# Kernel optimization log

Measured on AMD Instinct MI355X. Metric: run time of the kernel, lower is better.

Reference implementation:

```python
import math, functools
import jax, jax.numpy as jnp
from jax import lax
import numpy as np

D_MODEL = 2048
BATCH = 2
SEQ = 4096
DEPTH = 4
DEC_BATCH = 8
DEC_SEQ = 4
PAST_LEN = 16384

D_FF = 5504
EPS = 1e-6
N_BRANCH = 4
CONV_WIDTH = 3
W_CONV = 512
ATTN_GROUPS = ((128, 1), (512, 4), (2048, 16))
HEADS_PER_GROUP = 4
ATTN_HEAD_DIM = 64
N_ATTN_HEADS = HEADS_PER_GROUP * len(ATTN_GROUPS)
W_ATTN = N_ATTN_HEADS * ATTN_HEAD_DIM
ATTN_OUT = HEADS_PER_GROUP * ATTN_HEAD_DIM
GLA_HEADS = 4
GLA_DK = 64
GLA_DV = 128
GLA_LOW_RANK = 16
GLA_TAU = 16.0
GLA_CHUNK = 64
POOL_WINDOWS = (2, 4, 8, 16)
POOL_GROUP = 128
W_POOL = POOL_GROUP * len(POOL_WINDOWS)
POOL_HIST = max(POOL_WINDOWS) - 1
IN_SIZES = (W_CONV, W_CONV, W_CONV, W_ATTN, W_ATTN, W_ATTN,
            GLA_HEADS * GLA_DK, GLA_HEADS * GLA_DK, GLA_HEADS * GLA_DV, GLA_HEADS * GLA_DV,
            GLA_LOW_RANK, W_POOL, N_BRANCH * D_MODEL)
N_IN = sum(IN_SIZES)


def rmsnorm(x, g):
    xf = x.astype(jnp.float32)
    xf = xf * lax.rsqrt(jnp.mean(xf * xf, axis=-1, keepdims=True) + EPS)
    return xf.astype(x.dtype) * g


def swiglu(x, w_gate, w_up, w_down):
    return (jax.nn.silu(x @ w_gate) * (x @ w_up)) @ w_down


def alibi_slopes():
    i = jnp.arange(1, N_ATTN_HEADS + 1, dtype=jnp.float32)
    return jnp.exp2(-8.0 * i / N_ATTN_HEADS)


def short_conv(u, buf, w):
    T = u.shape[1]
    ext = jnp.concatenate([buf.astype(u.dtype), u], axis=1)
    z = ext[:, 0:T] * w[0]
    for i in range(1, CONV_WIDTH):
        z = z + ext[:, i:i + T] * w[i]
    return z, ext[:, T:]


def pool_mix(u, buf, pos0, w_grp, scale):
    B, T, _ = u.shape
    G = len(POOL_WINDOWS)
    ext = jnp.concatenate([buf.astype(u.dtype), u], axis=1)
    cs = jnp.cumsum(ext.astype(jnp.float32), axis=1)
    cs = jnp.pad(cs, ((0, 0), (1, 0), (0, 0))).reshape(B, POOL_HIST + T + 1, G, POOL_GROUP)
    pos = (pos0 + jnp.arange(T)).astype(jnp.float32)
    hi = cs[:, POOL_HIST + 1:]
    means = []
    for g, w in enumerate(POOL_WINDOWS):
        lo = cs[:, POOL_HIST + 1 - w: POOL_HIST + 1 - w + T, g]
        cnt = jnp.minimum(float(w), pos + 1.0)
        means.append((hi[:, :, g] - lo) / cnt[None, :, None])
    d = jnp.stack(means, axis=2) - u.reshape(B, T, G, POOL_GROUP).astype(jnp.float32)
    y = jnp.einsum('btgc,gcd->btgd', d.astype(u.dtype), w_grp).reshape(B, T, W_POOL) * scale
    return y, ext[:, T:]


def dilated_attn_prompt(q, k, v, slopes, window, dil):
    B, S, H, E = q.shape
    nk = window // dil
    M = S // dil
    nb = -(-M // nk)
    Mp = nb * nk

    def sub(a):
        a = a.reshape(B, M, dil, H, E).transpose(0, 2, 1, 3, 4)
        a = jnp.pad(a, ((0, 0), (0, 0), (0, Mp - M), (0, 0), (0, 0)))
        return a.reshape(B, dil, nb, nk, H, E)

    def with_prev(a):
        prev = jnp.pad(a, ((0, 0), (0, 0), (1, 0), (0, 0), (0, 0), (0, 0)))[:, :, :-1]
        return jnp.concatenate([prev, a], axis=3)

    qb = sub(q)
    kb = with_prev(sub(k))
    vb = with_prev(sub(v))
    s = jnp.einsum('brnqhe,brnkhe->brnhqk', qb, kb).astype(jnp.float32) / math.sqrt(E)
    qi = jnp.arange(nk)[:, None]
    ki = jnp.arange(2 * nk)[None, :]
    dist = qi - ki + nk
    key_sub = jnp.arange(nb)[:, None, None] * nk + ki[None] - nk
    valid = (dist >= 0) & (dist <= nk) & (key_sub >= 0)
    s = s - slopes[:, None, None] * (dist * dil).astype(jnp.float32)
    s = jnp.where(valid[:, None], s, -jnp.inf)
    m = jnp.max(s, axis=-1, keepdims=True)
    p = jnp.exp(s - m)
    l = jnp.sum(p, axis=-1, keepdims=True)
    o = jnp.einsum('brnhqk,brnkhe->brnhqe', p, vb.astype(jnp.float32)) / l
    lse = (m + jnp.log(l))[..., 0]

    def unsub(a):
        a = jnp.moveaxis(a, 3, 4)
        a = a.reshape((B, dil, Mp) + a.shape[4:])[:, :, :M]
        return jnp.moveaxis(a, 1, 2).reshape((B, S) + a.shape[3:])

    return unsub(o), unsub(lse)


def dilated_attn_sample(q, k_all, v_all, slopes, window, dil):
    B, T, H, E = q.shape
    L = k_all.shape[1] - T
    nk = window // dil
    steps = jnp.arange(nk + 1)
    idx = L + jnp.arange(T)[:, None] - steps[None, :] * dil
    valid = idx >= 0
    idx = jnp.maximum(idx, 0)
    kk = k_all[:, idx]
    vv = v_all[:, idx]
    s = jnp.einsum('bthe,btkhe->bthk', q, kk).astype(jnp.float32) / math.sqrt(E)
    s = s - slopes[:, None] * (steps * dil).astype(jnp.float32)[None, :]
    s = jnp.where(valid[:, None, :], s, -jnp.inf)
    m = jnp.max(s, axis=-1, keepdims=True)
    p = jnp.exp(s - m)
    l = jnp.sum(p, axis=-1, keepdims=True)
    o = jnp.einsum('bthk,btkhe->bthe', p, vv.astype(jnp.float32)) / l
    lse = (m + jnp.log(l))[..., 0]
    return o, lse


def merge_groups(outs, lses):
    w = jax.nn.softmax(jnp.stack(lses, 0), axis=0)
    o = jnp.sum(w[..., None] * jnp.stack(outs, 0), axis=0)
    return o.reshape(o.shape[:2] + (-1,))


def attend_prompt(q, k, v, slopes):
    outs, lses, bufs = [], [], []
    for g, (window, dil) in enumerate(ATTN_GROUPS):
        hs = slice(g * HEADS_PER_GROUP, (g + 1) * HEADS_PER_GROUP)
        o, lse = dilated_attn_prompt(q[:, :, hs], k[:, :, hs], v[:, :, hs], slopes[hs], window, dil)
        outs.append(o)
        lses.append(lse)
        n_keep = min(window, q.shape[1])
        bufs.append(jnp.stack([k[:, -n_keep:, hs], v[:, -n_keep:, hs]], axis=2))
    return merge_groups(outs, lses).astype(q.dtype), bufs


def attend_sample(q, k, v, slopes, caches):
    outs, lses, bufs = [], [], []
    for g, (window, dil) in enumerate(ATTN_GROUPS):
        hs = slice(g * HEADS_PER_GROUP, (g + 1) * HEADS_PER_GROUP)
        buf = caches[g]
        L = buf.shape[1]
        k_all = jnp.concatenate([buf[:, :, 0].astype(k.dtype), k[:, :, hs]], axis=1)
        v_all = jnp.concatenate([buf[:, :, 1].astype(v.dtype), v[:, :, hs]], axis=1)
        o, lse = dilated_attn_sample(q[:, :, hs], k_all, v_all, slopes[hs], window, dil)
        outs.append(o)
        lses.append(lse)
        bufs.append(jnp.stack([k_all[:, -L:], v_all[:, -L:]], axis=2))
    return merge_groups(outs, lses).astype(q.dtype), bufs


def gla_chunked(q, k, v, log_a, S0):
    B, T, H, K = q.shape
    V = v.shape[-1]
    C = min(GLA_CHUNK, T)
    n = -(-T // C)
    Tp = n * C

    def blocks(a):
        a = jnp.pad(a.astype(jnp.float32), ((0, 0), (0, Tp - T), (0, 0), (0, 0)))
        return a.reshape(B, n, C, H, a.shape[-1]).transpose(1, 0, 3, 2, 4)

    qf, kf, vf = blocks(q), blocks(k), blocks(v)
    b = jnp.cumsum(blocks(log_a), axis=3)
    b_last = b[:, :, :, -1:]
    q_t = qf * jnp.exp(b)
    k_t = kf * jnp.exp(-b)
    k_end = kf * jnp.exp(b_last - b)
    mask = jnp.tril(jnp.ones((C, C), dtype=bool))
    A = jnp.where(mask, jnp.einsum('nbhtk,nbhsk->nbhts', q_t, k_t), 0.0)
    o_intra = jnp.einsum('nbhts,nbhsv->nbhtv', A, vf)
    dS = jnp.einsum('nbhsk,nbhsv->nbhkv', k_end, vf)
    decay = jnp.exp(b_last[:, :, :, 0])

    def step(S, inp):
        dec, d = inp
        return dec[..., None] * S + d, S

    S_fin, S_prev = lax.scan(step, S0.astype(jnp.float32), (decay, dS))
    o = o_intra + jnp.einsum('nbhtk,nbhkv->nbhtv', q_t, S_prev)
    o = o.transpose(1, 0, 3, 2, 4).reshape(B, Tp, H, V)[:, :T]
    return o.astype(q.dtype), S_fin.astype(S0.dtype)


def token_mix(xn, p, conv_buf, pool_buf, gla_state, pos0, attend):
    B, T, _ = xn.shape
    split_at = np.cumsum(IN_SIZES)[:-1].tolist()
    (c_b, c_c, c_h, a_q, a_k, a_v, g_q, g_k, g_v, g_r, g_lr, pool_in, gate_in) = jnp.split(
        xn @ p['w_in'], split_at, axis=-1)
    z, conv_new = short_conv(c_c * c_h, conv_buf, p['conv_w'])
    y_a = c_b * z
    hd = (B, T, N_ATTN_HEADS, ATTN_HEAD_DIM)
    q = rmsnorm(a_q.reshape(hd), p['q_gain'])
    k = rmsnorm(a_k.reshape(hd), p['k_gain'])
    y_b, win_new = attend(q, k, a_v.reshape(hd))
    gq = g_q.reshape(B, T, GLA_HEADS, GLA_DK) * (GLA_DK ** -0.5)
    gk = g_k.reshape(B, T, GLA_HEADS, GLA_DK)
    gv = g_v.reshape(B, T, GLA_HEADS, GLA_DV)
    log_a = jax.nn.log_sigmoid((g_lr @ p['gla_w_a2'] + p['gla_b_a']).astype(jnp.float32)) / GLA_TAU
    o, gla_new = gla_chunked(gq, gk, gv, log_a.reshape(B, T, GLA_HEADS, GLA_DK), gla_state)
    y_c = rmsnorm(o, p['gla_norm']).reshape(B, T, GLA_HEADS * GLA_DV) * jax.nn.silu(g_r)
    y_d, pool_new = pool_mix(pool_in, pool_buf, pos0, p['pool_w'], p['pool_scale'])
    gates = jax.nn.sigmoid(gate_in.reshape(B, T, N_BRANCH, D_MODEL))
    merged = (gates[:, :, 0] * (y_a @ p['up_a']) + gates[:, :, 1] * (y_b @ p['up_b'])
              + gates[:, :, 2] * (y_c @ p['up_c']) + gates[:, :, 3] * (y_d @ p['up_d']))
    return merged @ p['w_out'], (conv_new, win_new, gla_new, pool_new)


def decoder_layer(x, p, conv_buf, pool_buf, gla_state, pos0, attend):
    x = x + 0.5 * swiglu(rmsnorm(x, p['n_ff1']), p['ff1_gate'], p['ff1_up'], p['ff1_down'])
    mix, new_state = token_mix(rmsnorm(x, p['n_mix']), p, conv_buf, pool_buf, gla_state, pos0, attend)
    x = x + mix
    x = x + 0.5 * swiglu(rmsnorm(x, p['n_ff2']), p['ff2_gate'], p['ff2_up'], p['ff2_down'])
    return x, new_state


def setup_inputs(seed: int = 0) -> dict:
    key = jax.random.key(seed)
    keys = iter(jax.random.split(key, 40))

    def nrm(shape, scale=1.0):
        return jax.random.normal(next(keys), shape, jnp.float32) * scale

    def gain(shape):
        return 1.0 + 0.02 * jax.random.normal(next(keys), shape, jnp.float32)

    d = {}
    d['x_prompt'] = nrm((BATCH, SEQ, D_MODEL))
    d['x_sample'] = nrm((DEC_BATCH, DEC_SEQ, D_MODEL))
    d['state_conv'] = nrm((DEPTH, DEC_BATCH, CONV_WIDTH - 1, W_CONV))
    for window, _ in ATTN_GROUPS:
        d['cache_w%d_kv' % window] = nrm((DEPTH, DEC_BATCH, min(window, PAST_LEN), 2, HEADS_PER_GROUP, ATTN_HEAD_DIM))
    d['state_gla'] = nrm((DEPTH, DEC_BATCH, GLA_HEADS, GLA_DK, GLA_DV))
# ... rest of the reference not shown
```

## Files before the change

kernel.hip:

```cpp
#include <hip/hip_runtime.h>
#include <cstdio>
#include <cstdint>
#include <cstring>
#ifndef PROBE_DUP
#define PROBE_DUP 0
#endif
namespace pg8 {
#define PG8_LAS __attribute__((address_space(3)))
typedef unsigned short bf16_t;
typedef short bf16x8 __attribute__((ext_vector_type(8)));
typedef float f32x4 __attribute__((ext_vector_type(4)));
typedef unsigned u32x4 __attribute__((ext_vector_type(4)));
constexpr int BM = 256, BK = 64, HALF = 128, HTB = HALF * BK * 2  , STAGE_BYTES = 8 * HTB, NXCD = 8, WGM = 8;

__host__ __device__ __forceinline__ int lds_byte(int r, int c) { const int st = (r >> 4) * 2 + (c >> 5), rr = r & 15, cc = c & 31, ob = rr * 64 + cc * 2; return st * 1024 + (ob ^ (((ob >> 9) & 1) << 5)); }
__host__ __device__ __forceinline__ void stage_rc(int b, int& R, int& C) { const int st = b / 1024, sb = b % 1024, swz = sb ^ (((sb >> 9) & 1) << 5); R = (st >> 1) * 16 + swz / 64; C = (st & 1) * 32 + (swz % 64) / 2; }
__host__ __device__ __forceinline__ int perm32(int rho) { const int n = rho >> 4, i = rho & 15; return 8 * (i >> 2) + 4 * n + (i & 3); }

struct Unit { int pm, pn, ri; };
struct Gemm { const bf16_t* A; const bf16_t* Bt; int M, N, K; };

struct StaticOrder {
    int nM, nN, nwg, G, c, rep;
    __host__ __device__ void init(int M, int N, int G_, int c_, int rep_ = 1) { nM = M / BM; nN = N / BM; nwg = nM * nN; G = G_; c = c_; rep = rep_; }
    __host__ __device__ bool next(int i, Unit& u) const {
        const long L = (long)i * G + c; if (L >= (long)rep * nwg) return false;
        int wgid = (int)(L % nwg);
#if (PROBE_DUP >> 15) & 1
        if (L >= nwg) wgid = 0;
#endif
        { const int q = nwg / NXCD, r = nwg % NXCD, xcd = wgid % NXCD, off = wgid / NXCD; wgid = (xcd < r ? xcd * (q + 1) : r * (q + 1) + (xcd - r) * q) + off; }
        const int nig = WGM * nN, gid = wgid / nig, fm = gid * WGM, gsz = (nM - fm) < WGM ? (nM - fm) : WGM;
        u.pm = fm + ((wgid % nig) % gsz); u.pn = (wgid % nig) / gsz; u.ri = (int)(L / nwg); return true;
    }
    __device__ __forceinline__ void a_ready(const Unit&) const {}
    __device__ __forceinline__ void done(const Unit&) const {}
};

template <class Epi, class Sched, bool ALIGN_EPI = false, bool SP2 = false>
__device__ __forceinline__ void gemm_phase(PG8_LAS unsigned char* lds, const Gemm g, const Sched S, const Epi E, const int tid) {
    const int wid = __builtin_amdgcn_readfirstlane(tid >> 6), lane = tid & 63, wr = wid >> 2, wc = wid & 3, fr = lane & 15, fq = lane >> 4;
    const int K = g.K, nt = K / BK;
    unsigned voffA[2], voffB[2];
#pragma unroll
    for (int i = 0; i < 2; ++i) { int R, C; stage_rc(tid * 16 + i * 8192, R, C); const int Rb = Epi::PERM ? ((R & ~31) + perm32(R & 31)) : R;
        voffA[i] = (unsigned)(R * K + C) * 2u; voffB[i] = (unsigned)(tid * 16 + i * 8192); (void)Rb; }
    const size_t kstep = (size_t)(BK * 2);
    const size_t hstep = (size_t)HALF * K * 2;
    const size_t tstep = 2 * hstep;
    const size_t kstepB = 32768, hstepB = 16384, tstepB = (size_t)nt * 32768;
    const unsigned ldsw = (unsigned)wid * 1024u;
    const int aoff = lds_byte(wr * 64 + fr, fq * 8), boff = lds_byte(wc * 32 + fr, fq * 8);
#define PG8_SA(b, h) (((b) * 2 + (h)) * HTB)
#define PG8_SB(b, h) ((4 + (b) * 2 + (h)) * HTB)
#define PG8_STAGE(bufoff, gbase, voff) do { _Pragma("unroll") for (int _i = 0; _i < 2; ++_i) \
        __builtin_amdgcn_global_load_lds((const unsigned*)((const char*)(gbase) + (voff)[_i]), (PG8_LAS unsigned*)(lds + (bufoff) + ldsw + _i * 8192), 16, 0, 0); } while (0)
#define PG8_LDA(dst, b, h) do { _Pragma("unroll") for (int m = 0; m < 4; ++m) _Pragma("unroll") for (int k = 0; k < 2; ++k) dst[m][k] = *(const PG8_LAS bf16x8*)(lds + PG8_SA(b, h) + aoff + m * 2048 + k * 1024); } while (0)
#define PG8_LDB(dst, b, h) do { _Pragma("unroll") for (int n = 0; n < 2; ++n) _Pragma("unroll") for (int k = 0; k < 2; ++k) dst[n][k] = *(const PG8_LAS bf16x8*)(lds + PG8_SB(b, h) + boff + n * 2048 + k * 1024); } while (0)
#define PG8_MMA(ai, bj, At, Bt) do { __builtin_amdgcn_s_setprio(1); _Pragma("unroll") for (int m = 0; m < 4; ++m) _Pragma("unroll") for (int n = 0; n < 2; ++n) _Pragma("unroll") for (int k = 0; k < 2; ++k) \
        acc[ai][bj][m][n] = __builtin_amdgcn_mfma_f32_16x16x32_bf16(Bt[n][k], At[m][k], acc[ai][bj][m][n], 0, 0, 0); __builtin_amdgcn_s_setprio(0); } while (0)
#define PG8_WAIT_V(n) asm volatile("s_waitcnt vmcnt(" #n ")" ::: "memory")
#define PG8_WAIT_L(n) asm volatile("s_waitcnt lgkmcnt(" #n ")" ::: "memory")
#define PG8_BAR __builtin_amdgcn_s_barrier()
#define PG8_SCHED __builtin_amdgcn_sched_barrier(0)
    Unit cur, nxt; int ui = 0;
    if (!S.next(0, cur)) return;
    f32x4 acc[2][2][4][2];
#pragma unroll
    for (int a = 0; a < 2; ++a)
#pragma unroll
        for (int b = 0; b < 2; ++b)
#pragma unroll
            for (int m = 0; m < 4; ++m)
#pragma unroll
                for (int n = 0; n < 2; ++n) acc[a][b][m][n] = (f32x4){0.f, 0.f, 0.f, 0.f};
    bf16x8 At[4][2], B0[2][2], B1[2][2];
    const char* cA = (const char*)g.A + (size_t)cur.pm * tstep; const char* cB = (const char*)g.Bt + (size_t)cur.pn * tstepB;
    S.a_ready(cur);
    if constexpr (SP2) {
        PG8_STAGE(PG8_SB(0, 0), cB, voffB); PG8_STAGE(PG8_SB(0, 1), cB + hstepB, voffB); PG8_STAGE(PG8_SA(0, 0), cA, voffA); PG8_STAGE(PG8_SA(0, 1), cA + hstep, voffA);
        if (wr == 1) PG8_BAR;
        PG8_WAIT_V(2); PG8_BAR;
// ... 284 lines not shown
#else
#define EPI_ST(ptr, val) (*(ptr) = (val))
#endif
typedef _Float16 h16x4 __attribute__((ext_vector_type(4)));
typedef _Float16 h16x8 __attribute__((ext_vector_type(8)));
constexpr size_t RAT_STRIDE = (size_t)MPAD * DM;

template <bool SK> __device__ __forceinline__ void scale_rows_rstd(AccRef acc, const unsigned long long* ss, int row0) {
#pragma unroll
    for (int ai = 0; ai < (SK ? 1 : 2); ++ai)
#pragma unroll
        for (int m = 0; m < (SK ? 2 : 4); ++m) {
            const float r = rsqrtf((float)ss[row0 + ai * 128 + m * 16] * (1.0f / (SS_FIX * DM)) + EPS);
#pragma unroll
            for (int bj = 0; bj < 2; ++bj)
#pragma unroll
                for (int n = 0; n < 2; ++n) acc[ai][bj][m][n] *= r;
        }
}

struct EpiSwiGLU {
    static constexpr bool PERM = false, AFTER_DRAIN = false, HAS_MID = false;
    unsigned char* ws; int nid;
    __device__ __forceinline__ void operator()(AccRef acc, const pg8::Unit& u, int wr, int wc, int fr, int fq) const { run<false>(acc, u, wr, wc, fr, fq); }
    template <bool SK> __device__ __forceinline__ void run(AccRef acc, const pg8::Unit& u, int wr, int wc, int fr_, int fq_) const {
        int fr = fr_, fq = fq_; asm volatile("" : "+v"(fr), "+v"(fq));
        bf16* H = (bf16*)(ws + WS_H);
        const int row0 = u.pm * 256 + wr * 64 + fr, col0 = u.pn * 128 + wc * 32 + 8 * fq;
        scale_rows_rstd<SK>(acc, (const unsigned long long*)(ws + WS_CTL + CTL_SS) + (size_t)nid * MPAD, row0);
#pragma unroll
        for (int ai = 0; ai < (SK ? 1 : 2); ++ai)
#pragma unroll
            for (int m = 0; m < (SK ? 2 : 4); ++m) {
                bf16* p = H + (size_t)(row0 + ai * 128 + m * 16) * DFF + col0;
                f32x4 h0, h1;
#pragma unroll
                for (int j = 0; j < 4; ++j) { h0[j] = siluf_(acc[ai][0][m][0][j]) * acc[ai][1][m][0][j]; h1[j] = siluf_(acc[ai][0][m][1][j]) * acc[ai][1][m][1][j]; }
                EPI_ST((u32x4*)p, pk8(h0, h1));
            }
    }
};

struct EpiResid {
    static constexpr bool PERM = false, AFTER_DRAIN = false, HAS_MID = false;
    unsigned char* ws; LAS unsigned char* lds; float scale; int fin; int nid;
    __device__ __forceinline__ void operator()(AccRef acc, const pg8::Unit& u, int wr, int wc, int fr, int fq) const { run<false>(acc, u, wr, wc, fr, fq); }
    template <bool SK> __device__ __forceinline__ void run(AccRef acc, const pg8::Unit& u, int wr, int wc, int fr_, int fq_) const {
        int fr = fr_, fq = fq_; asm volatile("" : "+v"(fr), "+v"(fq));
        bf16* XB = (bf16*)(ws + WS_XN);
        unsigned long long* ssp = (unsigned long long*)(ws + WS_CTL + CTL_SS) + (size_t)(nid < 0 ? 0 : nid) * MPAD;
        float* out = fin ? (float*)ldp(lds, PT_OUT) : nullptr;
        const float scale = (u.ri == 0) ? this->scale : 0.f; const int nid = (u.ri == 0) ? this->nid : -1;
        const int row0 = u.pm * 256 + wr * 64 + fr, col0 = u.pn * 256 + wc * 32 + 8 * fq;
#pragma unroll
        for (int ai = 0; ai < (SK ? 1 : 2); ++ai)
#pragma unroll
            for (int m = 0; m < (SK ? 2 : 4); ++m) {
                const int row = row0 + ai * 128 + m * 16;
                bf16* xr = XB + (size_t)row * DM + col0;
                float sq = 0.f;
#pragma unroll
                for (int bj = 0; bj < 2; ++bj) {
                    float xo[8]; unpk8(*(const u32x4*)(xr + bj * 128), xo);
                    f32x4 v0, v1;
#pragma unroll
                    for (int j = 0; j < 4; ++j) { v0[j] = xo[j] + scale * acc[ai][bj][m][0][j]; v1[j] = xo[4 + j] + scale * acc[ai][bj][m][1][j]; }
                    if (out != nullptr && row < MR) { float* o = out + (size_t)row * DM + col0 + bj * 128; *(f32x4*)o = v0; *(f32x4*)(o + 4) = v1; }
                    const u32x4 w = pk8(v0, v1);
                    EPI_ST((u32x4*)(xr + bj * 128), w);
                    float xn[8]; unpk8(w, xn);
#pragma unroll
                    for (int j = 0; j < 8; ++j) sq += xn[j] * xn[j];
                }
                { const int ln = fq * 16 + fr; sq += shx(sq, 16, ln); sq += shx(sq, 32, ln); }
                if (nid >= 0 && fq == 0) atomicAdd(ssp + row, (unsigned long long)(sq * SS_FIX + 0.5f));
            }
    }
};

struct EpiMergeCat {
    static constexpr bool PERM = false, AFTER_DRAIN = false, HAS_MID = true;
    unsigned char* ws;
    __device__ __forceinline__ void apply(f32x4 (&acc)[2][2][4][2], const pg8::Unit& u, int s, int wr, int wc, int fr_, int fq_) const {
        int fr = fr_, fq = fq_; asm volatile("" : "+v"(fr), "+v"(fq));
        const _Float16* R = (const _Float16*)(ws + WS_GATE) + (size_t)s * RAT_STRIDE;
        const int row0 = u.pm * 256 + wr * 64 + fr, col0 = u.pn * 256 + wc * 32 + 8 * fq;
        h16x8 r[2][4][2];
#pragma unroll
        for (int ai = 0; ai < 2; ++ai)
#pragma unroll
            for (int m = 0; m < 4; ++m)
#pragma unroll
                for (int bj = 0; bj < 2; ++bj) r[ai][m][bj] = *(const h16x8*)(R + (size_t)(row0 + ai * 128 + m * 16) * DM + col0 + bj * 128);
#pragma unroll
        for (int ai = 0; ai < 2; ++ai)
#pragma unroll
            for (int m = 0; m < 4; ++m)
#pragma unroll
                for (int bj = 0; bj < 2; ++bj)
#pragma unroll
                    for (int j = 0; j < 4; ++j) { acc[ai][bj][m][0][j] *= (float)r[ai][m][bj][j]; acc[ai][bj][m][1][j] *= (float)r[ai][m][bj][4 + j]; }
    }
    __device__ __forceinline__ void mid(f32x4 (&acc)[2][2][4][2], const pg8::Unit& u, int t, int wr, int wc, int fr, int fq) const {
        apply(acc, u, (t == 8) ? 0 : (t == 12 ? 1 : 2), wr, wc, fr, fq);
    }
    __device__ __forceinline__ void operator()(AccRef acc, const pg8::Unit& u, int wr, int wc, int fr_, int fq_) const {
        apply(acc, u, 3, wr, wc, fr_, fq_);
        int fr = fr_, fq = fq_; asm volatile("" : "+v"(fr), "+v"(fq));
        bf16* MRG = (bf16*)(ws + WS_MRG);
        const int row0 = u.pm * 256 + wr * 64 + fr, col0 = u.pn * 256 + wc * 32 + 8 * fq;
#pragma unroll
        for (int ai = 0; ai < 2; ++ai)
#pragma unroll
            for (int m = 0; m < 4; ++m)
#pragma unroll
                for (int bj = 0; bj < 2; ++bj) EPI_ST((u32x4*)(MRG + (size_t)(row0 + ai * 128 + m * 16) * DM + col0 + bj * 128), pk8(acc[ai][bj][m][0], acc[ai][bj][m][1]));
    }
};
template <int MODE>
struct EpiMergeS {
    static constexpr bool PERM = false, AFTER_DRAIN = false, HAS_MID = false;
    unsigned char* ws; int br;
    template <bool SK> __device__ __forceinline__ void run(AccRef acc, const pg8::Unit& u, int wr, int wc, int fr, int fq) const {
        float* P = (float*)(ws + WS_PM); bf16* MRG = (bf16*)(ws + WS_MRG);
        const int row0 = u.pm * 256 + wr * 64 + fr, col0 = u.pn * 256 + wc * 32 + 8 * fq;
#pragma unroll
        for (int m = 0; m < 2; ++m) {
            const int row = row0 + m * 16;
#pragma unroll
            for (int bj = 0; bj < 2; ++bj) {
                const int c = col0 + bj * 128;
                float g[8];
                { const _Float16* R = (const _Float16*)(ws + WS_GATE) + (size_t)row * DM + c;
                  const h16x8 r3 = *(const h16x8*)(R + 3 * RAT_STRIDE);
#pragma unroll
                  for (int j = 0; j < 8; ++j) g[j] = (float)r3[j];
#pragma unroll
                  for (int s = 2; s >= 0; --s) if (s >= br) { const h16x8 rs = *(const h16x8*)(R + (size_t)s * RAT_STRIDE);
#pragma unroll
                      for (int j = 0; j < 8; ++j) g[j] *= (float)rs[j]; } }
                f32x4 v0, v1;
#pragma unroll
                for (int j = 0; j < 4; ++j) { v0[j] = g[j] * acc[0][bj][m][0][j]; v1[j] = g[4 + j] * acc[0][bj][m][1][j]; }
                float* pp = P + (size_t)(row - MP) * DM + c;
                if (MODE != 0) { v0 += *(const f32x4*)pp; v1 += *(const f32x4*)(pp + 4); }
                if (MODE == 2) *(u32x4*)(MRG + (size_t)row * DM + c) = pk8(v0, v1);
                else { *(f32x4*)pp = v0; *(f32x4*)(pp + 4) = v1; }
            }
        }
// ... 408 lines not shown
                const int kk = 32 * half + i;
                const f32x4* a = (const f32x4*)(Wk + (size_t)kk * N_IN);
                float sum = 0.f;
#pragma unroll
                for (int q = 0; q < 4; ++q) { const f32x4 av = a[q]; sum += av[0] * w2[4 * q] + av[1] * w2[4 * q + 1] + av[2] * w2[4 * q + 2] + av[3] * w2[4 * q + 3]; }
                tile[kk * PB_P + 33 * (c >> 5) + (c & 31)] = sum * gmix[64 * kb + kk];
            }
            pblk_writeout(lds, wl + WE_IN + ((size_t)T_Z * (DM / 64) + kb) * 16384, DM, 1, tid);
        } else {
            const int q = r - 32, T = q % 8, kb = q / 8, gg = kb >> 1, i0 = (kb & 1) * 64;
            LAS float* pw = (LAS float*)(lds + PB_PW_OFF);
            { const f32x4* src = (const f32x4*)(ldp(lds, 20) + ((size_t)l * 4 + gg) * 128 * 128 + (size_t)i0 * 128);
              for (int e = tid; e < 64 * 32; e += NTHR) ((LAS f32x4*)pw)[e] = src[e]; }
            LDS_WAIT(); __builtin_amdgcn_s_barrier(); asm volatile("" ::: "memory");
            const int n = tid & 255, half = tid >> 8;
            const float* SC = ldp(lds, 21) + (size_t)l * 512 + gg * 128;
            const float* UD = ldp(lds, 25) + (size_t)l * 512 * DM + (size_t)(gg * 128) * DM + 256 * T + n;
            float a[32];
#pragma unroll
            for (int j = 0; j < 32; ++j) a[j] = 0.f;
#pragma unroll 2
            for (int c = 0; c < 128; ++c) {
                const float uv = UD[(size_t)c * DM] * SC[c];
#pragma unroll
                for (int j = 0; j < 32; ++j) a[j] += pw[(32 * half + j) * 128 + c] * uv;
            }
#pragma unroll
            for (int j = 0; j < 32; ++j) tile[(32 * half + j) * PB_P + 33 * (n >> 5) + (n & 31)] = a[j];
            pblk_writeout(lds, wl + WE_UPCAT + ((size_t)T * (YK / 64) + YO_D / 64 + kb) * 16384, YK, 1, tid);
        }
    }
}
constexpr int DEFER_WG0 = 96, DEFER_WGS = 160, DEFER_PER_WG = 9, DEFER_N = (DEFER_WGS * DEFER_PER_WG < 1376) ? DEFER_WGS * DEFER_PER_WG : 1376;
__device__ __forceinline__ bool pblk_deferred(int blk) {
    const int l = blk / PB_LAYER, r = blk % PB_LAYER;
    if (r < 1376) return l >= 1 && r < DEFER_N;
    if (r < 2 * 1376) return (r - 1376) < DEFER_N;
    return false;
}
__device__ __forceinline__ bool pblk_special(int blk) {
    int r = blk % PB_LAYER - (2 * 1376 + 2 * 688);
    if (r < 0) return false;
    if (r < 1792) return (r % 56) == T_Z;
    r -= 1792 + 64 + 32 + 64; return r >= 0 && r < 64;
}
#define PB_NEXT(I) { while (cand < count && ((skip_deferred && pblk_deferred(first + cand)) || pblk_special(first + cand))) cand += stride; I = cand < count ? cand : -1; cand += stride; }
#define PB_LOAD(D, V, GV, I) { pblk_decode(lds, WB, first + ((I) >= 0 ? (I) : i0), wave, lane, D); if ((I) < 0) { D.src = dummy; D.ldw = 0; } pblk_load(D, V, GV); }
#define PB_STEP(CUR, VCUR, GCUR, INEXT, NXT2, VNXT2, GNXT2, INXT2) { PB_NEXT(INXT2); \
        PB_LOAD(NXT2, VNXT2, GNXT2, INXT2) \
        pblk_finish<MODE>(lds, CUR, VCUR, GCUR, tid); \
        if (INEXT < 0) break; }
template <int MODE = 0>
__device__ __forceinline__ void prologue_blocks(LAS unsigned char* lds, bf16* WB, int first, int count, int start, int stride, int tid, bool skip_deferred) {
    const int lane = tid & 63, wave = __builtin_amdgcn_readfirstlane(tid >> 6);
    BDesc A, B, C; f32x4 va[8], vb[8], vc[8], ga[2], gb[2], gc[2];
    int cand = start, ia, ib, ic;
    PB_NEXT(ia); if (ia < 0) return;
    const int i0 = ia; const float* dummy = ldp(lds, 8) + 4 * lane;
    PB_LOAD(A, va, ga, ia)
    PB_NEXT(ib);
    PB_LOAD(B, vb, gb, ib)
#pragma unroll 1
    for (;;) {
        PB_STEP(A, va, ga, ib, C, vc, gc, ic)
        PB_STEP(B, vb, gb, ic, A, va, ga, ia)
        PB_STEP(C, vc, gc, ia, B, vb, gb, ib)
    }
}
#undef PB_STEP
#undef PB_LOAD
#undef PB_NEXT

__device__ __forceinline__ void x_init_pass(const float* xp, const float* xs, bf16* XB, unsigned long long* ss0, int gw, int NGW, int lane) {
    for (int row = gw; row < MPAD; row += NGW) {
        u32x2* o = (u32x2*)(XB + (size_t)row * DM) + lane;
        if (row >= MR) {
#pragma unroll
            for (int j = 0; j < 8; ++j) { u32x2 z; z.x = 0u; z.y = 0u; o[64 * j] = z; }
            continue;
        }
        const f32x4* xr = (const f32x4*)(row < MP ? xp + (size_t)row * DM : xs + (size_t)(row - MP) * DM) + lane;
        float ss = 0.f;
#pragma unroll
        for (int j = 0; j < 8; ++j) { const f32x4 v = xr[64 * j]; u32x2 w; w.x = pk2(v[0], v[1]); w.y = pk2(v[2], v[3]); o[64 * j] = w;
            const float a0 = bflo(w.x), a1 = bfhi(w.x), a2 = bflo(w.y), a3 = bfhi(w.y); ss += (a0 * a0 + a1 * a1) + (a2 * a2 + a3 * a3); }
        ss = wave_sum(ss, lane);
        if (lane == 0) ss0[row] = (unsigned long long)(ss * SS_FIX + 0.5f);
    }
}

constexpr int CC_N0 = DEPTH * NB_S * (128 - TS) * 128, CC_N1 = DEPTH * NB_S * (512 - TS) * 128, CC_N2 = DEPTH * NB_S * (2048 - TS) * 128, CACHE_COPY_N = CC_N0 + CC_N1 + CC_N2;
__device__ __forceinline__ void cache_copy_range(const float* c128, const float* c512, const float* c2048, float* out, int i0, int i1, int t, int nt) {
    for (int i = i0 + t; i < i1; i += nt) {
        int ii = i, gi = 0;
        if (ii >= CC_N0) { ii -= CC_N0; gi = 1; if (ii >= CC_N1) { ii -= CC_N1; gi = 2; } }
        const int W = win_of(gi), per = (W - TS) * 128, lb = ii / per, j = ii - lb * per;
        const f32x4* src = (const f32x4*)(gi == 0 ? c128 : (gi == 1 ? c512 : c2048)); f32x4* dst = (f32x4*)(out + offw_s(gi));
        __builtin_nontemporal_store(__builtin_nontemporal_load(src + (size_t)lb * W * 128 + TS * 128 + j), dst + (size_t)lb * W * 128 + j);
    }
}

__device__ __forceinline__ s16x4 ds_tr16(const LAS unsigned char* p) { return __builtin_amdgcn_ds_read_tr16_b64_v4i16((LAS s16x4*)p); }
__device__ __forceinline__ bf16x8 cat4(s16x4 a, s16x4 b) { bf16x8 r; r[0] = a[0]; r[1] = a[1]; r[2] = a[2]; r[3] = a[3]; r[4] = b[0]; r[5] = b[1]; r[6] = b[2]; r[7] = b[3]; return r; }
__device__ __forceinline__ bf16x8 pk8v(f32x4 a, f32x4 b) { const u32x4 w = pk8(a, b); return __builtin_bit_cast(bf16x8, w); }

constexpr int ATT_UNITS = NB_P * 12 * 32;
constexpr int ATT_PITCH = 144;
__device__ __forceinline__ void attn_unit(LAS unsigned char* lds, const bf16* Q, const bf16* K, const bf16* V, float* AO, float* LSE, int unit, int tid) {
    const int lane = tid & 63, w = tid >> 6, fr = lane & 15, g = lane >> 4;
    const int blk = unit & 31, bh = unit >> 5, h = bh % 12, b = bh / 12;
    const int gi = h >> 2, dl = dil_of(gi);
    const int r = blk % dl, nb = blk / dl;
    LAS unsigned char* Ks = lds; LAS unsigned char* Vs = lds + 256 * ATT_PITCH;
    for (int c = tid; c < 2048; c += NTHR) {
        const int ki = c >> 3, ch = c & 7, ksub = nb * 128 + ki - 128;
        u32x4 kv = {0u, 0u, 0u, 0u}, vv = {0u, 0u, 0u, 0u};
        if (ksub >= 0) { const size_t off = (size_t)(b * SEQ + r + dl * ksub) * 768 + h * 64 + ch * 8; kv = *(const u32x4*)(K + off); vv = *(const u32x4*)(V + off); }
// ... 383 lines not shown
#ifndef MK_UNROLL_LAYERS
#define MK_UNROLL_LAYERS 1
#endif
#ifndef MK_PER_PHASE
#define MK_PER_PHASE 0
#endif

struct Args { const float* in[31]; float* out; unsigned char* ws; int ph_lo, ph_hi; };
static_assert(sizeof(Args) == 31 * 8 + 8 + 8 + 8, "Args has no padding");

__device__ __forceinline__ unsigned char* launder(unsigned char* p) { unsigned long long v = (unsigned long long)p; asm volatile("" : "+s"(v)); return (unsigned char*)(GAS unsigned char*)v; }
__device__ __forceinline__ int opq_v(int x) { asm volatile("" : "+v"(x)); return x; }
__device__ __forceinline__ int opq_s(int x) { asm volatile("" : "+s"(x)); return x; }

#define IN(k) (lo <= (k) && (k) < hi)
#define SEAM(k) do { if (IN((k) + 1)) { XcdBarrier bar_; bar_.bar = (unsigned*)(WSP() + WS_CTL) + CW_BAR; bar_.x = xb_xcc_id(); bar_.st = (volatile LAS unsigned*)(lds + MISC_OFF) + 8; REP(13) xcd_barrier(bar_, tid); } } while (0)
#define GW (bid * NWAVES + wave)
#define NGW (G * NWAVES)
#define GT (bid * NTHR + tid)
#define NGT (G * NTHR)
#define WSP() launder((unsigned char*)ldp(lds, PT_WS))
#define IDS() const int wave = opq_s(wave0), lane = (int)__builtin_amdgcn_mbcnt_hi(~0u, __builtin_amdgcn_mbcnt_lo(~0u, (unsigned)opq_v(0))), tid = wave * 64 + lane, G = opq_s(G0), bid = opq_s(bid0); (void)lane; (void)wave; (void)G; (void)bid
struct Ctx { LAS unsigned char* lds; int tid0, wave0, G0, bid0, lo, hi; };
#define CTX_LOCALS() LAS unsigned char* lds = c.lds; const int tid0 = c.tid0, wave0 = c.wave0, G0 = c.G0, bid0 = c.bid0, lo = c.lo, hi = c.hi; (void)lds; (void)tid0; (void)wave0; (void)G0; (void)bid0; (void)lo; (void)hi

__device__ __forceinline__ void ff_part(const Ctx c, const int l, const int f) {
    CTX_LOCALS();
    const int pb = 1 + l * PH_PER_LAYER;
    const int fb = pb + (f ? 10 : 0);
    if (IN(fb + 1)) {
        { IDS(); unsigned char* ws = WSP(); const bf16* wl = (const bf16*)(ws + WS_W) + (size_t)l * WE_LAYER;
          pg8::Gemm g{(const bf16*)(ws + WS_XN), wl + (f ? WE_GU2 : WE_GU1), MP, NGU, DM}; pg8::StaticOrder S; S.init(MP, NGU, G, bid, RM(4));
          EpiSwiGLU E{ws, 3 * l + (f ? 2 : 0)};
          pg8::gemm_phase<EpiSwiGLU, pg8::StaticOrder, PROBE_ALIGN_GU, PROBE_SP2>(lds + RING_OFF, g, S, E, tid); }
        { IDS(); unsigned char* ws = WSP(); const bf16* wl = (const bf16*)(ws + WS_W) + (size_t)l * WE_LAYER; EpiSwiGLU E{ws, 3 * l + (f ? 2 : 0)};
          for (int su = G - 1 - bid; su < RM(9) * (NGU / 64); su += G) skinny_unit<EpiSwiGLU>(lds + RING_OFF, (const bf16*)(ws + WS_XN), wl + (f ? WE_GU2 : WE_GU1), DM, su % (NGU / 64), E, tid); }
        { IDS(); unsigned char* ws = WSP();
          const int dfirst = (f == 0) ? l * PB_LAYER + 1376 : (l + 1) * PB_LAYER;
          if (G == 256 && bid >= DEFER_WG0 && (f == 0 || l < DEPTH - 1)) prologue_blocks(lds, (bf16*)(ws + WS_W), dfirst, DEFER_N, bid - DEFER_WG0, DEFER_WGS, tid, false);
          { const int slot = 2 * l + f; const int c0 = (int)((long)CACHE_COPY_N * slot / 10), c1 = (slot == 7) ? CACHE_COPY_N : (int)((long)CACHE_COPY_N * (slot + 1) / 10);
            if (G == 256) { if (bid >= DEFER_WG0) cache_copy_range(ldp(lds, 3), ldp(lds, 4), ldp(lds, 5), (float*)ldp(lds, PT_OUT), c0, c1, (bid - DEFER_WG0) * NTHR + tid, DEFER_WGS * NTHR); }
            else cache_copy_range(ldp(lds, 3), ldp(lds, 4), ldp(lds, 5), (float*)ldp(lds, PT_OUT), c0, c1, GT, NGT); } }
        IDS();
        SEAM(fb + 1);
    }
    if (IN(fb + 2)) {
        { IDS(); unsigned char* ws = WSP(); const bf16* wl = (const bf16*)(ws + WS_W) + (size_t)l * WE_LAYER;
          pg8::Gemm g{(const bf16*)(ws + WS_H), wl + (f ? WE_D2 : WE_D1), MP, DM, DFF}; pg8::StaticOrder S; S.init(MP, DM, G, bid, RM(10));
          EpiResid E{ws, lds, 0.5f, (f == 1 && l == DEPTH - 1) ? 1 : 0, (f == 0) ? 3 * l + 1 : (l < DEPTH - 1 ? 3 * l + 3 : -1)};
          pg8::gemm_phase<EpiResid, pg8::StaticOrder, PROBE_ALIGN_RES, PROBE_SP2>(lds + RING_OFF, g, S, E, tid); }
        { IDS(); unsigned char* ws = WSP(); const bf16* wl = (const bf16*)(ws + WS_W) + (size_t)l * WE_LAYER; EpiResid E{ws, lds, 0.5f, (f == 1 && l == DEPTH - 1) ? 1 : 0, (f == 0) ? 3 * l + 1 : (l < DEPTH - 1 ? 3 * l + 3 : -1)};
          for (int su = G - 1 - bid; su < DM / 64; su += G) skinny_unit<EpiResid>(lds + RING_OFF, (const bf16*)(ws + WS_H), wl + (f ? WE_D2 : WE_D1), DFF, su, E, tid); }
        IDS();
        SEAM(fb + 2);
    }
}

__device__ __forceinline__ void mixer_part(const Ctx c, const int l) {
    CTX_LOCALS();
    const int pb = 1 + l * PH_PER_LAYER;
    if (IN(pb + 4)) {
        { IDS(); unsigned char* ws = WSP(); const bf16* wl = (const bf16*)(ws + WS_W) + (size_t)l * WE_LAYER;
          pg8::Gemm g{(const bf16*)(ws + WS_XN), wl + WE_IN, MP, NWIN, DM}; pg8::StaticOrder S; S.init(MP, NWIN, G, bid, RM(3));
          EpiWin E{ws, ldp(lds, 15) + (size_t)l * 768, ldp(lds, 16) + (size_t)l * 768, ldp(lds, 18) + (size_t)l * 256, (float*)ldp(lds, PT_OUT), l, 3 * l + 1};
          pg8::gemm_phase<EpiWin, pg8::StaticOrder, PROBE_ALIGN_WIN, PROBE_SP2>(lds + RING_OFF, g, S, E, tid); }
        { IDS(); unsigned char* ws = WSP(); const bf16* wl = (const bf16*)(ws + WS_W) + (size_t)l * WE_LAYER;
          EpiWin E{ws, ldp(lds, 15) + (size_t)l * 768, ldp(lds, 16) + (size_t)l * 768, ldp(lds, 18) + (size_t)l * 256, (float*)ldp(lds, PT_OUT), l, 3 * l + 1};
          for (int su = G - 1 - bid; su < RM(9) * (NWIN / 64); su += G) skinny_unit<EpiWin>(lds + RING_OFF, (const bf16*)(ws + WS_XN), wl + WE_IN, DM, su % (NWIN / 64), E, tid); }
        IDS();
        SEAM(pb + 4);
    }
    if (IN(pb + 5)) {
        IDS();
        { unsigned char* ws = WSP();
          for (int u = bid; u < RM(1) * ATT_UNITS; u += G) attn_unit(lds, (const bf16*)(ws + WS_Q), (const bf16*)(ws + WS_K), (const bf16*)(ws + WS_V), (float*)(ws + WS_AO), (float*)(ws + WS_LSE), u % ATT_UNITS, tid); }
        { unsigned char* ws = WSP();
          for (int u2 = bid; u2 < RM(5) * (GLA_UNITS / 2); u2 += G) gla_ds_unit(lds + (tid >> 8) * GLA_HALF, (const bf16*)(ws + WS_GK), (const bf16*)(ws + WS_GV), (const float*)(ws + WS_LA), (float*)(ws + WS_DS), (float*)(ws + WS_DEC), 2 * (u2 % (GLA_UNITS / 2)) + (tid >> 8), tid & 255); }
        { unsigned char* ws = WSP();
          conv_pool_pass((const bf16*)(ws + WS_CB), (const bf16*)(ws + WS_U), (const bf16*)(ws + WS_PIN), ldp(lds, 14), ldp(lds, 2), ldp(lds, 7), (bf16*)(ws + WS_YCAT), (bf16*)(ws + WS_YCAT), l, GT, NGT, RM(6)); }
        REP(8) { const int su = (NGW - 1 - GW);
          if (su < NB_S * TS * 12) { unsigned char* ws = WSP(); attn_sample_wave((const bf16*)(ws + WS_Q), (const bf16*)(ws + WS_K), (const bf16*)(ws + WS_V), ldp(lds, 3), ldp(lds, 4), ldp(lds, 5), (float*)(ws + WS_AO), (float*)(ws + WS_LSE), l, su, lane); } }
        REP(8) { unsigned char* ws = WSP();
          for (int u = bid - 64; u >= 0 && u < NB_S * 4; u += G) gla_sample_unit((LAS float*)lds, (const bf16*)(ws + WS_GQ), (const bf16*)(ws + WS_GK), (const bf16*)(ws + WS_GV), (const bf16*)(ws + WS_GR), (const float*)(ws + WS_LA), ldp(lds, 6), ldp(lds, 19) + (size_t)l * 128, (bf16*)(ws + WS_YCAT), (float*)ldp(lds, PT_OUT), l, u, tid); }
        SEAM(pb + 5);
    }
    if (IN(pb + 6)) {
        IDS(); unsigned char* ws = WSP();
        gla_scan_pass((const float*)(ws + WS_DS), (const float*)(ws + WS_DEC), (bf16*)(ws + WS_SP), (float*)ldp(lds, PT_OUT), l, GT, RM(7));
        attn_merge_pass((const float*)(ws + WS_AO), (const float*)(ws + WS_LSE), (bf16*)(ws + WS_YCAT), GT, NGT, RM(7));
        SEAM(pb + 6);
    }
    if (IN(pb + 7)) {
        IDS(); unsigned char* ws = WSP();
        for (int u2 = bid; u2 < RM(5) * (GLA_UNITS / 2); u2 += G) gla_out_unit(lds + (tid >> 8) * GLA_HALF, (const bf16*)(ws + WS_GQ), (const bf16*)(ws + WS_GK), (const bf16*)(ws + WS_GV), (const bf16*)(ws + WS_GR), (const float*)(ws + WS_LA), (const bf16*)(ws + WS_SP), ldp(lds, 19) + (size_t)l * 128, (bf16*)(ws + WS_YCAT), 2 * (u2 % (GLA_UNITS / 2)) + (tid >> 8), tid & 255);
        SEAM(pb + 7);
    }
    if (IN(pb + 8)) {
        REP(11) {
        { IDS(); unsigned char* ws = WSP(); const bf16* wl = (const bf16*)(ws + WS_W) + (size_t)l * WE_LAYER; pg8::StaticOrder S; S.init(MP, DM, G, bid);
          pg8::Gemm g{(const bf16*)(ws + WS_YCAT), wl + WE_UPCAT, MP, DM, YK}; EpiMergeCat E{ws};
          pg8::gemm_phase<EpiMergeCat, pg8::StaticOrder, true, PROBE_SP2>(lds + RING_OFF, g, S, E, tid); }
        { IDS(); unsigned char* ws = WSP(); const bf16* wl = (const bf16*)(ws + WS_W) + (size_t)l * WE_LAYER; const bf16* yc = (const bf16*)(ws + WS_YCAT); const bf16* uc = wl + WE_UPCAT;
          for (int su = G - 1 - bid; su < DM / 64; su += G) skinny_merge_unit(lds + RING_OFF, ws, yc, uc, su, tid); }
        }
        IDS();
        SEAM(pb + 8);
    }
    if (IN(pb + 9)) {
        { IDS(); unsigned char* ws = WSP(); const bf16* wl = (const bf16*)(ws + WS_W) + (size_t)l * WE_LAYER;
          pg8::Gemm g{(const bf16*)(ws + WS_MRG), wl + WE_OUT, MP, DM, DM}; pg8::StaticOrder S; S.init(MP, DM, G, bid, RM(12));
          EpiResid E{ws, lds, 1.0f, 0, 3 * l + 2};
#if (PROBE_DUP >> 14) & 1
          { pg8::Gemm g0{(const bf16*)(ws + WS_MRG), wl + WE_OUT, MP, DM, 256}; EpiResid E0{ws, lds, 0.0f, 0, -1};
            pg8::gemm_phase<EpiResid, pg8::StaticOrder, PROBE_ALIGN_RES, PROBE_SP2>(lds + RING_OFF, g0, S, E0, tid); }
#endif
          pg8::gemm_phase<EpiResid, pg8::StaticOrder, PROBE_ALIGN_RES, PROBE_SP2>(lds + RING_OFF, g, S, E, tid); }
        { IDS(); unsigned char* ws = WSP(); const bf16* wl = (const bf16*)(ws + WS_W) + (size_t)l * WE_LAYER; EpiResid E{ws, lds, 1.0f, 0, 3 * l + 2};
          for (int su = G - 1 - bid; su < DM / 64; su += G) skinny_unit<EpiResid>(lds + RING_OFF, (const bf16*)(ws + WS_MRG), wl + WE_OUT, DM, su, E, tid); }
        IDS();
        SEAM(pb + 9);
    }
}

__global__ void __launch_bounds__(NTHR, 2) fwd_kernel(Args args) {
    extern __shared__ __attribute__((aligned(16))) unsigned char lds_raw[];
    LAS unsigned char* lds = (LAS unsigned char*)lds_raw;
    const int tid0 = threadIdx.x; const int wave0 = __builtin_amdgcn_readfirstlane(tid0 >> 6);
    const int G0 = gridDim.x, bid0 = blockIdx.x;
    { const int tid = tid0; for (int u = tid; u < (LDS_BYTES - LDSCTL_OFF) / 4; u += NTHR) ((LAS unsigned*)(lds + LDSCTL_OFF))[u] = 0u; }
    __syncthreads();
    if (tid0 == 0) {
        LAS unsigned long long* pt = (LAS unsigned long long*)(lds + PT_OFF);
#pragma unroll
        for (int i = 0; i < 31; ++i) pt[i] = (unsigned long long)args.in[i];
        pt[PT_OUT] = (unsigned long long)args.out; pt[PT_WS] = (unsigned long long)args.ws;
    }
    __syncthreads();
    if (!MK_PER_PHASE) (void)xcd_barrier_post((unsigned*)(args.ws + WS_CTL) + CW_BAR, (volatile LAS unsigned*)(lds + MISC_OFF) + 8);
    const int lo = args.ph_lo, hi = args.ph_hi;

    if (IN(0)) {
        IDS(); unsigned char* ws = WSP(); float* out = (float*)ldp(lds, PT_OUT);
        REP(0) { prologue_blocks(lds, (bf16*)(ws + WS_W), 0, DEPTH * PB_LAYER, bid, G, tid, G == 256); prologue_specials(lds, (bf16*)(ws + WS_W), G - 1 - bid, G, tid); }
#if (PROBE_DUP >> 16) & 1
        prologue_blocks<1>(lds, (bf16*)(ws + WS_W), 0, DEPTH * PB_LAYER, bid, G, tid, G == 256);
#endif
#if (PROBE_DUP >> 17) & 1
        prologue_blocks<2>(lds, (bf16*)(ws + WS_W), 0, DEPTH * PB_LAYER, bid, G, tid, G == 256);
#endif
// ... 46 lines not shown
```

Measured before the change: 7.211 ms.

## Store GEMM A-operand activations in pre-tiled swizzled layout and defer more weight blocks

Activation buffers that feed the GEMMs (normalized residual X, SwiGLU hidden H, merged MRG) are now written by their producer epilogues and by the init pass in a tile-major, pre-swizzled layout that matches the LDS staging layout. The GEMM phase gains an A_TILED mode, so A loads become contiguous 32 KB tiles instead of strided row reads. This is meant to cut address computation and improve coalescing of global-to-LDS loads. Separately, the deferred weight-prologue list is extended to also cover part of the down-projection weight blocks, which are handled by otherwise idle workgroups. The risk is that any consumer still reading these buffers row-major, such as the skinny paths or other readers of XN/H/MRG, would see inconsistent data.

```diff
diff --git a/kernel.hip b/kernel.hip
--- a/kernel.hip
+++ b/kernel.hip
@@ -37,17 +37,17 @@
     __device__ __forceinline__ void done(const Unit&) const {}
 };
 
-template <class Epi, class Sched, bool ALIGN_EPI = false, bool SP2 = false>
+template <class Epi, class Sched, bool ALIGN_EPI = false, bool SP2 = false, bool A_TILED = false>
 __device__ __forceinline__ void gemm_phase(PG8_LAS unsigned char* lds, const Gemm g, const Sched S, const Epi E, const int tid) {
     const int wid = __builtin_amdgcn_readfirstlane(tid >> 6), lane = tid & 63, wr = wid >> 2, wc = wid & 3, fr = lane & 15, fq = lane >> 4;
     const int K = g.K, nt = K / BK;
     unsigned voffA[2], voffB[2];
 #pragma unroll
     for (int i = 0; i < 2; ++i) { int R, C; stage_rc(tid * 16 + i * 8192, R, C); const int Rb = Epi::PERM ? ((R & ~31) + perm32(R & 31)) : R;
-        voffA[i] = (unsigned)(R * K + C) * 2u; voffB[i] = (unsigned)(tid * 16 + i * 8192); (void)Rb; }
-    const size_t kstep = (size_t)(BK * 2);
-    const size_t hstep = (size_t)HALF * K * 2;
-    const size_t tstep = 2 * hstep;
+        voffA[i] = A_TILED ? (unsigned)(tid * 16 + i * 8192) : (unsigned)(R * K + C) * 2u; voffB[i] = (unsigned)(tid * 16 + i * 8192); (void)Rb; }
+    const size_t kstep = A_TILED ? (size_t)32768 : (size_t)(BK * 2);
+    const size_t hstep = A_TILED ? (size_t)16384 : (size_t)HALF * K * 2;
+    const size_t tstep = A_TILED ? (size_t)nt * 32768 : 2 * hstep;
     const size_t kstepB = 32768, hstepB = 16384, tstepB = (size_t)nt * 32768;
     const unsigned ldsw = (unsigned)wid * 1024u;
     const int aoff = lds_byte(wr * 64 + fr, fq * 8), boff = lds_byte(wc * 32 + fr, fq * 8);
@@ -398,7 +398,8 @@
         for (int ai = 0; ai < (SK ? 1 : 2); ++ai)
 #pragma unroll
             for (int m = 0; m < (SK ? 2 : 4); ++m) {
-                bf16* p = H + (size_t)(row0 + ai * 128 + m * 16) * DFF + col0;
+                bf16* p = SK ? H + (size_t)(row0 + ai * 128 + m * 16) * DFF + col0
+                             : (bf16*)((char*)H + ((size_t)(u.pm * (DFF / 64) + 2 * u.pn + (wc >> 1)) * 2 + ai) * 16384 + ((4 * wr + m) * 2 + (wc & 1)) * 1024 + ((fr * 64 + 16 * fq) ^ ((fr >> 3) << 5)));
                 f32x4 h0, h1;
 #pragma unroll
                 for (int j = 0; j < 4; ++j) { h0[j] = siluf_(acc[ai][0][m][0][j]) * acc[ai][1][m][0][j]; h1[j] = siluf_(acc[ai][0][m][1][j]) * acc[ai][1][m][1][j]; }
@@ -423,17 +424,19 @@
 #pragma unroll
             for (int m = 0; m < (SK ? 2 : 4); ++m) {
                 const int row = row0 + ai * 128 + m * 16;
-                bf16* xr = XB + (size_t)row * DM + col0;
+                char* xr = (char*)XB + (SK ? ((size_t)row * DM + col0) * 2
+                                           : ((size_t)(u.pm * (DM / 64) + 4 * u.pn + (wc >> 1)) * 2 + ai) * 16384 + ((4 * wr + m) * 2 + (wc & 1)) * 1024 + ((fr * 64 + 16 * fq) ^ ((fr >> 3) << 5)));
+                constexpr size_t BJS = SK ? 256 : 65536;
                 float sq = 0.f;
 #pragma unroll
                 for (int bj = 0; bj < 2; ++bj) {
-                    float xo[8]; unpk8(*(const u32x4*)(xr + bj * 128), xo);
+                    float xo[8]; unpk8(*(const u32x4*)(xr + bj * BJS), xo);
                     f32x4 v0, v1;
 #pragma unroll
                     for (int j = 0; j < 4; ++j) { v0[j] = xo[j] + scale * acc[ai][bj][m][0][j]; v1[j] = xo[4 + j] + scale * acc[ai][bj][m][1][j]; }
                     if (out != nullptr && row < MR) { float* o = out + (size_t)row * DM + col0 + bj * 128; *(f32x4*)o = v0; *(f32x4*)(o + 4) = v1; }
                     const u32x4 w = pk8(v0, v1);
-                    EPI_ST((u32x4*)(xr + bj * 128), w);
+                    EPI_ST((u32x4*)(xr + bj * BJS), w);
                     float xn[8]; unpk8(w, xn);
 #pragma unroll
                     for (int j = 0; j < 8; ++j) sq += xn[j] * xn[j];
@@ -480,7 +483,9 @@
 #pragma unroll
             for (int m = 0; m < 4; ++m)
 #pragma unroll
-                for (int bj = 0; bj < 2; ++bj) EPI_ST((u32x4*)(MRG + (size_t)(row0 + ai * 128 + m * 16) * DM + col0 + bj * 128), pk8(acc[ai][bj][m][0], acc[ai][bj][m][1]));
+                for (int bj = 0; bj < 2; ++bj)
+                    EPI_ST((u32x4*)((char*)MRG + ((size_t)(u.pm * (DM / 64) + 4 * u.pn + 2 * bj + (wc >> 1)) * 2 + ai) * 16384 + ((4 * wr + m) * 2 + (wc & 1)) * 1024 + ((fr * 64 + 16 * fq) ^ ((fr >> 3) << 5))),
+                           pk8(acc[ai][bj][m][0], acc[ai][bj][m][1]));
     }
 };
 template <int MODE>
@@ -955,10 +960,14 @@
     }
 }
 constexpr int DEFER_WG0 = 96, DEFER_WGS = 160, DEFER_PER_WG = 9, DEFER_N = (DEFER_WGS * DEFER_PER_WG < 1376) ? DEFER_WGS * DEFER_PER_WG : 1376;
+constexpr int DEFER_X = 224;
+static_assert(DEFER_N == 1376, "the slot list jumps from the end of a gate|up matrix to a down matrix");
 __device__ __forceinline__ bool pblk_deferred(int blk) {
     const int l = blk / PB_LAYER, r = blk % PB_LAYER;
     if (r < 1376) return l >= 1 && r < DEFER_N;
     if (r < 2 * 1376) return (r - 1376) < DEFER_N;
+    if (r < 2 * 1376 + 688) return l >= 1 && (r - 2 * 1376) < DEFER_X;
+    if (r < 2 * 1376 + 2 * 688) return (r - 2 * 1376 - 688) < DEFER_X;
     return false;
 }
 __device__ __forceinline__ bool pblk_special(int blk) {
@@ -967,14 +976,15 @@
     if (r < 1792) return (r % 56) == T_Z;
     r -= 1792 + 64 + 32 + 64; return r >= 0 && r < 64;
 }
-#define PB_NEXT(I) { while (cand < count && ((skip_deferred && pblk_deferred(first + cand)) || pblk_special(first + cand))) cand += stride; I = cand < count ? cand : -1; cand += stride; }
-#define PB_LOAD(D, V, GV, I) { pblk_decode(lds, WB, first + ((I) >= 0 ? (I) : i0), wave, lane, D); if ((I) < 0) { D.src = dummy; D.ldw = 0; } pblk_load(D, V, GV); }
+#define PB_BLK(i) (first + (i) + ((i) >= jump_at ? jump : 0))
+#define PB_NEXT(I) { while (cand < count && ((skip_deferred && pblk_deferred(PB_BLK(cand))) || pblk_special(PB_BLK(cand)))) cand += stride; I = cand < count ? cand : -1; cand += stride; }
+#define PB_LOAD(D, V, GV, I) { const int li_ = (I) >= 0 ? (I) : i0; pblk_decode(lds, WB, PB_BLK(li_), wave, lane, D); if ((I) < 0) { D.src = dummy; D.ldw = 0; } pblk_load(D, V, GV); }
 #define PB_STEP(CUR, VCUR, GCUR, INEXT, NXT2, VNXT2, GNXT2, INXT2) { PB_NEXT(INXT2); \
         PB_LOAD(NXT2, VNXT2, GNXT2, INXT2) \
         pblk_finish<MODE>(lds, CUR, VCUR, GCUR, tid); \
         if (INEXT < 0) break; }
 template <int MODE = 0>
-__device__ __forceinline__ void prologue_blocks(LAS unsigned char* lds, bf16* WB, int first, int count, int start, int stride, int tid, bool skip_deferred) {
+__device__ __forceinline__ void prologue_blocks(LAS unsigned char* lds, bf16* WB, int first, int count, int start, int stride, int tid, bool skip_deferred, int jump_at = 0x7fffffff, int jump = 0) {
     const int lane = tid & 63, wave = __builtin_amdgcn_readfirstlane(tid >> 6);
     BDesc A, B, C; f32x4 va[8], vb[8], vc[8], ga[2], gb[2], gc[2];
     int cand = start, ia, ib, ic;
@@ -993,19 +1003,25 @@
 #undef PB_STEP
 #undef PB_LOAD
 #undef PB_NEXT
+#undef PB_BLK
 
 __device__ __forceinline__ void x_init_pass(const float* xp, const float* xs, bf16* XB, unsigned long long* ss0, int gw, int NGW, int lane) {
     for (int row = gw; row < MPAD; row += NGW) {
         u32x2* o = (u32x2*)(XB + (size_t)row * DM) + lane;
+        if (row < MP) {
+            const int R = row & 127, C = 4 * (lane & 15);
+            o = (u32x2*)((char*)XB + ((size_t)((row >> 8) * (DM / 64) + (lane >> 4)) * 2 + ((row >> 7) & 1)) * 16384 + pg8::lds_byte(R, C));
+        }
+        const int ostep = row < MP ? 4 * 32768 / 8 : 64;
         if (row >= MR) {
 #pragma unroll
-            for (int j = 0; j < 8; ++j) { u32x2 z; z.x = 0u; z.y = 0u; o[64 * j] = z; }
+            for (int j = 0; j < 8; ++j) { u32x2 z; z.x = 0u; z.y = 0u; o[ostep * j] = z; }
             continue;
         }
         const f32x4* xr = (const f32x4*)(row < MP ? xp + (size_t)row * DM : xs + (size_t)(row - MP) * DM) + lane;
         float ss = 0.f;
 #pragma unroll
-        for (int j = 0; j < 8; ++j) { const f32x4 v = xr[64 * j]; u32x2 w; w.x = pk2(v[0], v[1]); w.y = pk2(v[2], v[3]); o[64 * j] = w;
+        for (int j = 0; j < 8; ++j) { const f32x4 v = xr[64 * j]; u32x2 w; w.x = pk2(v[0], v[1]); w.y = pk2(v[2], v[3]); o[ostep * j] = w;
             const float a0 = bflo(w.x), a1 = bfhi(w.x), a2 = bflo(w.y), a3 = bfhi(w.y); ss += (a0 * a0 + a1 * a1) + (a2 * a2 + a3 * a3); }
         ss = wave_sum(ss, lane);
         if (lane == 0) ss0[row] = (unsigned long long)(ss * SS_FIX + 0.5f);
@@ -1455,12 +1471,12 @@
         { IDS(); unsigned char* ws = WSP(); const bf16* wl = (const bf16*)(ws + WS_W) + (size_t)l * WE_LAYER;
           pg8::Gemm g{(const bf16*)(ws + WS_XN), wl + (f ? WE_GU2 : WE_GU1), MP, NGU, DM}; pg8::StaticOrder S; S.init(MP, NGU, G, bid, RM(4));
           EpiSwiGLU E{ws, 3 * l + (f ? 2 : 0)};
-          pg8::gemm_phase<EpiSwiGLU, pg8::StaticOrder, PROBE_ALIGN_GU, PROBE_SP2>(lds + RING_OFF, g, S, E, tid); }
+          pg8::gemm_phase<EpiSwiGLU, pg8::StaticOrder, PROBE_ALIGN_GU, PROBE_SP2, true>(lds + RING_OFF, g, S, E, tid); }
         { IDS(); unsigned char* ws = WSP(); const bf16* wl = (const bf16*)(ws + WS_W) + (size_t)l * WE_LAYER; EpiSwiGLU E{ws, 3 * l + (f ? 2 : 0)};
           for (int su = G - 1 - bid; su < RM(9) * (NGU / 64); su += G) skinny_unit<EpiSwiGLU>(lds + RING_OFF, (const bf16*)(ws + WS_XN), wl + (f ? WE_GU2 : WE_GU1), DM, su % (NGU / 64), E, tid); }
         { IDS(); unsigned char* ws = WSP();
           const int dfirst = (f == 0) ? l * PB_LAYER + 1376 : (l + 1) * PB_LAYER;
-          if (G == 256 && bid >= DEFER_WG0 && (f == 0 || l < DEPTH - 1)) prologue_blocks(lds, (bf16*)(ws + WS_W), dfirst, DEFER_N, bid - DEFER_WG0, DEFER_WGS, tid, false);
+          if (G == 256 && bid >= DEFER_WG0 && (f == 0 || l < DEPTH - 1)) prologue_blocks(lds, (bf16*)(ws + WS_W), dfirst, DEFER_N + DEFER_X, bid - DEFER_WG0, DEFER_WGS, tid, false, DEFER_N, (f == 0) ? 688 : 1376);
           { const int slot = 2 * l + f; const int c0 = (int)((long)CACHE_COPY_N * slot / 10), c1 = (slot == 7) ? CACHE_COPY_N : (int)((long)CACHE_COPY_N * (slot + 1) / 10);
             if (G == 256) { if (bid >= DEFER_WG0) cache_copy_range(ldp(lds, 3), ldp(lds, 4), ldp(lds, 5), (float*)ldp(lds, PT_OUT), c0, c1, (bid - DEFER_WG0) * NTHR + tid, DEFER_WGS * NTHR); }
             else cache_copy_range(ldp(lds, 3), ldp(lds, 4), ldp(lds, 5), (float*)ldp(lds, PT_OUT), c0, c1, GT, NGT); } }
@@ -1471,7 +1487,7 @@
         { IDS(); unsigned char* ws = WSP(); const bf16* wl = (const bf16*)(ws + WS_W) + (size_t)l * WE_LAYER;
           pg8::Gemm g{(const bf16*)(ws + WS_H), wl + (f ? WE_D2 : WE_D1), MP, DM, DFF}; pg8::StaticOrder S; S.init(MP, DM, G, bid, RM(10));
           EpiResid E{ws, lds, 0.5f, (f == 1 && l == DEPTH - 1) ? 1 : 0, (f == 0) ? 3 * l + 1 : (l < DEPTH - 1 ? 3 * l + 3 : -1)};
-          pg8::gemm_phase<EpiResid, pg8::StaticOrder, PROBE_ALIGN_RES, PROBE_SP2>(lds + RING_OFF, g, S, E, tid); }
+          pg8::gemm_phase<EpiResid, pg8::StaticOrder, PROBE_ALIGN_RES, PROBE_SP2, true>(lds + RING_OFF, g, S, E, tid); }
         { IDS(); unsigned char* ws = WSP(); const bf16* wl = (const bf16*)(ws + WS_W) + (size_t)l * WE_LAYER; EpiResid E{ws, lds, 0.5f, (f == 1 && l == DEPTH - 1) ? 1 : 0, (f == 0) ? 3 * l + 1 : (l < DEPTH - 1 ? 3 * l + 3 : -1)};
           for (int su = G - 1 - bid; su < DM / 64; su += G) skinny_unit<EpiResid>(lds + RING_OFF, (const bf16*)(ws + WS_H), wl + (f ? WE_D2 : WE_D1), DFF, su, E, tid); }
         IDS();
@@ -1486,7 +1502,7 @@
         { IDS(); unsigned char* ws = WSP(); const bf16* wl = (const bf16*)(ws + WS_W) + (size_t)l * WE_LAYER;
           pg8::Gemm g{(const bf16*)(ws + WS_XN), wl + WE_IN, MP, NWIN, DM}; pg8::StaticOrder S; S.init(MP, NWIN, G, bid, RM(3));
           EpiWin E{ws, ldp(lds, 15) + (size_t)l * 768, ldp(lds, 16) + (size_t)l * 768, ldp(lds, 18) + (size_t)l * 256, (float*)ldp(lds, PT_OUT), l, 3 * l + 1};
-          pg8::gemm_phase<EpiWin, pg8::StaticOrder, PROBE_ALIGN_WIN, PROBE_SP2>(lds + RING_OFF, g, S, E, tid); }
+          pg8::gemm_phase<EpiWin, pg8::StaticOrder, PROBE_ALIGN_WIN, PROBE_SP2, true>(lds + RING_OFF, g, S, E, tid); }
         { IDS(); unsigned char* ws = WSP(); const bf16* wl = (const bf16*)(ws + WS_W) + (size_t)l * WE_LAYER;
           EpiWin E{ws, ldp(lds, 15) + (size_t)l * 768, ldp(lds, 16) + (size_t)l * 768, ldp(lds, 18) + (size_t)l * 256, (float*)ldp(lds, PT_OUT), l, 3 * l + 1};
           for (int su = G - 1 - bid; su < RM(9) * (NWIN / 64); su += G) skinny_unit<EpiWin>(lds + RING_OFF, (const bf16*)(ws + WS_XN), wl + WE_IN, DM, su % (NWIN / 64), E, tid); }
@@ -1537,7 +1553,7 @@
           { pg8::Gemm g0{(const bf16*)(ws + WS_MRG), wl + WE_OUT, MP, DM, 256}; EpiResid E0{ws, lds, 0.0f, 0, -1};
             pg8::gemm_phase<EpiResid, pg8::StaticOrder, PROBE_ALIGN_RES, PROBE_SP2>(lds + RING_OFF, g0, S, E0, tid); }
 #endif
-          pg8::gemm_phase<EpiResid, pg8::StaticOrder, PROBE_ALIGN_RES, PROBE_SP2>(lds + RING_OFF, g, S, E, tid); }
+          pg8::gemm_phase<EpiResid, pg8::StaticOrder, PROBE_ALIGN_RES, PROBE_SP2, true>(lds + RING_OFF, g, S, E, tid); }
         { IDS(); unsigned char* ws = WSP(); const bf16* wl = (const bf16*)(ws + WS_W) + (size_t)l * WE_LAYER; EpiResid E{ws, lds, 1.0f, 0, 3 * l + 2};
           for (int su = G - 1 - bid; su < DM / 64; su += G) skinny_unit<EpiResid>(lds + RING_OFF, (const bf16*)(ws + WS_MRG), wl + WE_OUT, DM, su, E, tid); }
         IDS();
```

Result: no change. 7.162 ms (-0.7%).
